# Kernel optimization log

Measured on AMD Instinct MI355X. Metric: run time of the kernel, lower is better.

The kernel has to match this reference:

```python
"""Hybrid streaming-encoder trunk: 4 post-norm (DeepNorm) residual layers over a shared
residual stream, interleaving two chunk-causal token mixers.

  layer i uses mixer (i mod 2):
    0 -> A: chunked softmax attention with a learned clipped relative-position bias
            (each frame reads its own 64-frame chunk and the previous 8 chunks)
    1 -> B: forgetting attention (FoX): softmax logits + sum_{s<j<=t} log f_j,
            per-frame causal, swept in 128-query blocks
  Each mixer branch is widened Mamba-block style: its single input projection
  yields q | k | v | z, and the attention output is multiplied by SiLU(z)
  before the output projection. There is no separate channel mixer.
  x <- LayerNorm(alpha * x + mixer(x)),  alpha = (2*DEPTH)^(1/4).

Inputs:  x (BATCH, SEQ, D_MODEL) float32 plus per-layer parameters.
Output:  (BATCH, SEQ, D_MODEL).
"""
import math
import jax, jax.numpy as jnp
from jax import lax

D_MODEL = 1024
BATCH = 8
SEQ = 8192
DEPTH = 4

CHUNK = 64
N_PAST_CHUNKS = 8
N_MIXERS = 2
N_HEADS = 16
HEAD_DIM = 64
MIX_WIDTH = N_HEADS * HEAD_DIM
MAX_REL = 128
Q_BLOCK = 128
N_A_LAYERS = (DEPTH + N_MIXERS - 1) // N_MIXERS
N_B_LAYERS = DEPTH // N_MIXERS
LN_EPS = 1e-5
NEG_INF = -1e30
DEEPNORM_ALPHA = (2.0 * DEPTH) ** 0.25
DEEPNORM_BETA = (8.0 * DEPTH) ** -0.25


def layer_norm(x, g, b):
    xf = x.astype(jnp.float32)
    mu = jnp.mean(xf, axis=-1, keepdims=True)
    var = jnp.mean(jnp.square(xf - mu), axis=-1, keepdims=True)
    y = (xf - mu) * lax.rsqrt(var + LN_EPS) * g.astype(jnp.float32) + b.astype(jnp.float32)
    return y.astype(x.dtype)


def split_heads(t):
    b, s, _ = t.shape
    return t.reshape(b, s, N_HEADS, HEAD_DIM).transpose(0, 2, 1, 3)


def merge_heads(t):
    b, h, s, d = t.shape
    return t.transpose(0, 2, 1, 3).reshape(b, s, h * d)


def chunk_relpos_attention(q, k, v, rel_bias):
    """q,k,v: (B,H,S,dh); rel_bias: (H, 2*MAX_REL+1). Each chunk attends to the
    gathered band of its own chunk plus the N_PAST_CHUNKS previous chunks."""
    b, h, s, d = q.shape
    n_chunks = s // CHUNK
    pad = N_PAST_CHUNKS * CHUNK
    band = (N_PAST_CHUNKS + 1) * CHUNK
    kp = jnp.pad(k, ((0, 0), (0, 0), (pad, 0), (0, 0)))
    vp = jnp.pad(v, ((0, 0), (0, 0), (pad, 0), (0, 0)))
    qi = jnp.arange(CHUNK)[:, None]
    kj = jnp.arange(band)[None, :]
    rel_idx = jnp.clip(qi - kj + pad, -MAX_REL, MAX_REL) + MAX_REL
    bias = rel_bias.astype(jnp.float32)[:, rel_idx]
    scale = 1.0 / math.sqrt(d)

    def one_chunk(c):
        start = c * CHUNK
        qc = lax.dynamic_slice_in_dim(q, start, CHUNK, axis=2)
        kc = lax.dynamic_slice_in_dim(kp, start, band, axis=2)
        vc = lax.dynamic_slice_in_dim(vp, start, band, axis=2)
        logits = jnp.einsum('bhqd,bhkd->bhqk', qc, kc).astype(jnp.float32) * scale + bias
        valid = (start - pad + jnp.arange(band)) >= 0
        logits = jnp.where(valid[None, None, None, :], logits, NEG_INF)
        p = jax.nn.softmax(logits, axis=-1).astype(v.dtype)
        return jnp.einsum('bhqk,bhkd->bhqd', p, vc)

    out = lax.map(one_chunk, jnp.arange(n_chunks))
    return out.transpose(1, 2, 0, 3, 4).reshape(b, h, s, d)


def forgetting_attention(q, k, v, log_f):
    """q,k,v: (B,H,S,dh); log_f: (B,H,S) float32 log forget gates.
    logit[t,s] = q_t.k_s/sqrt(dh) + F[t] - F[s], F = cumsum(log f), s <= t."""
    b, h, s, d = q.shape
    n_blocks = s // Q_BLOCK
    cum_f = jnp.cumsum(log_f, axis=-1)
    q_blocks = q.reshape(b, h, n_blocks, Q_BLOCK, d).transpose(2, 0, 1, 3, 4)
    f_blocks = cum_f.reshape(b, h, n_blocks, Q_BLOCK).transpose(2, 0, 1, 3)
    kpos = jnp.arange(s)
    scale = 1.0 / math.sqrt(d)

    def one_block(args):
        qb, fb, blk = args
        qpos = blk * Q_BLOCK + jnp.arange(Q_BLOCK)
        logits = jnp.einsum('bhqd,bhkd->bhqk', qb, k).astype(jnp.float32) * scale
        logits = logits + fb[..., :, None] - cum_f[..., None, :]
        mask = kpos[None, :] <= qpos[:, None]
        logits = jnp.where(mask[None, None], logits, NEG_INF)
        p = jax.nn.softmax(logits, axis=-1).astype(v.dtype)
        return jnp.einsum('bhqk,bhkd->bhqd', p, v)

    out = lax.map(one_block, (q_blocks, f_blocks, jnp.arange(n_blocks)))
    return out.transpose(1, 2, 0, 3, 4).reshape(b, h, s, d)


def mixer_a(x, w_in, rel_bias, w_out):
    h = x @ w_in
    q, k, v, z = jnp.split(h, 4, axis=-1)
    o = merge_heads(chunk_relpos_attention(split_heads(q), split_heads(k), split_heads(v), rel_bias))
    return (o * jax.nn.silu(z)) @ w_out


def mixer_b(x, w_in, w_f, b_f, w_out):
    h = x @ w_in
    q, k, v, z = jnp.split(h, 4, axis=-1)
    log_f = jax.nn.log_sigmoid((x @ w_f + b_f).astype(jnp.float32))
    log_f = log_f.transpose(0, 2, 1)
    o = merge_heads(forgetting_attention(split_heads(q), split_heads(k), split_heads(v), log_f))
    return (o * jax.nn.silu(z)) @ w_out


def _in_proj(key, n):
    w = jax.random.normal(key, (n, D_MODEL, 4 * MIX_WIDTH), jnp.float32) * D_MODEL ** -0.5
    col_scale = jnp.concatenate([
        jnp.ones((2 * MIX_WIDTH,), jnp.float32),
        jnp.full((MIX_WIDTH,), DEEPNORM_BETA, jnp.float32),
        jnp.ones((MIX_WIDTH,), jnp.float32)])
    return w * col_scale


def _out_proj(key, n):
    return jax.random.normal(key, (n, MIX_WIDTH, D_MODEL), jnp.float32) * (MIX_WIDTH ** -0.5) * DEEPNORM_BETA


def setup_inputs(seed: int = 0) -> dict:
    key = jax.random.key(seed)
    ks = jax.random.split(key, 10)
    x = jax.random.normal(ks[0], (BATCH, SEQ, D_MODEL), jnp.float32)
    w_in_a = _in_proj(ks[1], N_A_LAYERS)
    rel_bias_a = jax.random.normal(ks[2], (N_A_LAYERS, N_HEADS, 2 * MAX_REL + 1), jnp.float32) * 0.1
    w_out_a = _out_proj(ks[3], N_A_LAYERS)
    w_in_b = _in_proj(ks[4], N_B_LAYERS)
    w_f_b = jax.random.normal(ks[5], (N_B_LAYERS, D_MODEL, N_HEADS), jnp.float32) * D_MODEL ** -0.5
    b_f_b = 2.0 + 0.5 * jax.random.normal(ks[6], (N_B_LAYERS, N_HEADS), jnp.float32)
    w_out_b = _out_proj(ks[7], N_B_LAYERS)
    ln_g = 1.0 + 0.05 * jax.random.normal(ks[8], (DEPTH, D_MODEL), jnp.float32)
    ln_b = 0.02 * jax.random.normal(ks[9], (DEPTH, D_MODEL), jnp.float32)
    return {"x": x, "w_in_a": w_in_a, "rel_bias_a": rel_bias_a, "w_out_a": w_out_a,
            "w_in_b": w_in_b, "w_f_b": w_f_b, "b_f_b": b_f_b, "w_out_b": w_out_b,
            "ln_g": ln_g, "ln_b": ln_b}


def reference(x, w_in_a, rel_bias_a, w_out_a, w_in_b, w_f_b, b_f_b, w_out_b, ln_g, ln_b):
    for i in range(DEPTH):
        j = i // N_MIXERS
        if i % N_MIXERS == 0:
            y = mixer_a(x, w_in_a[j], rel_bias_a[j], w_out_a[j])
        else:
            y = mixer_b(x, w_in_b[j], w_f_b[j], b_f_b[j], w_out_b[j])
        x = layer_norm(DEEPNORM_ALPHA * x + y, ln_g[i], ln_b[i])
    return x
```

## Files before the change

kernel.hip:

```cpp
#include <hip/hip_runtime.h>
#include <hip/hip_cooperative_groups.h>
#include <cstdio>
#include <cstdint>
namespace cg = cooperative_groups;

typedef unsigned short bf16_t;
typedef short bf16x8 __attribute__((ext_vector_type(8)));
typedef float f32x4 __attribute__((ext_vector_type(4)));
typedef float f32x16 __attribute__((ext_vector_type(16)));
typedef unsigned u32x4 __attribute__((ext_vector_type(4)));
typedef unsigned u32x2 __attribute__((ext_vector_type(2)));

constexpr int DM = 1024, NB = 8, SEQ = 8192, MTOK = NB * SEQ, NH = 16, DEPTH = 4;
constexpr float LN_EPS = 1e-5f;
constexpr float ALPHA = 1.681792830507429f;
constexpr float LOG2E = 1.4426950408889634f;
constexpr int LDS_BYTES = 131072;

constexpr size_t WS_XB = 0;
constexpr size_t WS_QKVZ = WS_XB + (size_t)MTOK * 1024 * 2;
constexpr size_t WS_VT = WS_QKVZ + (size_t)MTOK * 4096 * 2;
constexpr size_t WS_G = WS_VT + (size_t)MTOK * 1024 * 2;
constexpr size_t WS_WIN = WS_G + (size_t)MTOK * 1024 * 2;
constexpr size_t WS_WOUT = WS_WIN + (size_t)DEPTH * 4096 * 1024 * 2;
constexpr size_t WS_F = WS_WOUT + (size_t)DEPTH * 1024 * 1024 * 2;
constexpr size_t WS_NRM = WS_F + (size_t)NB * NH * SEQ * 4;
constexpr size_t WS_CTR = WS_NRM + (size_t)2 * 1024 * 128 * 4;
constexpr size_t WS_STATS = WS_CTR + 256;
constexpr size_t WS_END = WS_STATS + (size_t)MTOK * 2 * 4;

extern __shared__ __attribute__((aligned(16))) unsigned char g_shm[];

struct Params {
    const float* x; const float* w_in_a; const float* rel_bias_a; const float* w_out_a;
    const float* w_in_b; const float* w_f_b; const float* b_f_b; const float* w_out_b;
    const float* ln_g; const float* ln_b;
    float* out; unsigned char* ws;
};

typedef __bf16 bf16x2_t __attribute__((ext_vector_type(2)));
typedef float f32x2_t __attribute__((ext_vector_type(2)));
__device__ __forceinline__ unsigned cvt_pk_bf16(float lo, float hi) { const f32x2_t v = {lo, hi}; const bf16x2_t r = __builtin_convertvector(v, bf16x2_t); return __builtin_bit_cast(unsigned, r); }
__device__ __forceinline__ float ld_coh(const float* p) { return __hip_atomic_load(p, __ATOMIC_RELAXED, __HIP_MEMORY_SCOPE_AGENT); }
template <int CTRL> __device__ __forceinline__ float dpp_f(float v) { return __int_as_float(__builtin_amdgcn_update_dpp(0, __float_as_int(v), CTRL, 0xf, 0xf, false)); }
__device__ __forceinline__ float bf_lo(unsigned u) { return __uint_as_float(u << 16); }
__device__ __forceinline__ float bf_hi(unsigned u) { return __uint_as_float(u & 0xffff0000u); }

#define LAS __attribute__((address_space(3)))
constexpr int BK = 64, HALF = 128, HTB = HALF * BK * 2, GK = 1024;
__device__ __forceinline__ int lds_byte(int r, int c) { const int st = (r >> 4) * 2 + (c >> 5), rr = r & 15, cc = c & 31, ob = rr * 64 + cc * 2; return st * 1024 + (ob ^ (((ob >> 9) & 1) << 5)); }
__device__ __forceinline__ void stage_rc(int b, int& R, int& C) { const int st = b / 1024, sb = b % 1024, swz = sb ^ (((sb >> 9) & 1) << 5); R = (st >> 1) * 16 + swz / 64; C = (st & 1) * 32 + (swz % 64) / 2; }
__device__ __forceinline__ int perm32(int rho) { const int n = rho >> 4, i = rho & 15; return 8 * (i >> 2) + 4 * n + (i & 3); }

__device__ __forceinline__ void tile_map(int L, int nM, int nN, int& pm, int& pn) {
    const int nwg = nM * nN; int wgid = L;
    { const int q = nwg / 8, r = nwg % 8, xcd = wgid % 8, off = wgid / 8; wgid = (xcd < r ? xcd * (q + 1) : r * (q + 1) + (xcd - r) * q) + off; }
    const int nig = 8 * nN, gid = wgid / nig, fm = gid * 8, gsz = (nM - fm) < 8 ? (nM - fm) : 8;
    pm = fm + ((wgid % nig) % gsz); pn = (wgid % nig) / gsz;
}

struct Unit { int pm, pn; };
constexpr size_t TSTEP = (size_t)256 * GK * 2;
struct Sched {
    int mode;
    const char* XB; const char* W; int G, c;
    __device__ __forceinline__ bool next(int i, Unit& u) const {
        if (mode == 1) { const int panel = c + (i >> 2) * G; if (panel >= 256) return false; u.pm = panel; u.pn = i & 3; return true; }
        const long L = (long)i * G + c; if (L >= 4096) return false;
        tile_map((int)L, 256, 16, u.pm, u.pn); return true;
    }
    __device__ __forceinline__ bool vt(const Unit& u) const { return mode == 0 && u.pn >= 8 && u.pn < 12; }
    __device__ __forceinline__ const char* pA(const Unit& u) const { return vt(u) ? W + (size_t)u.pn * TSTEP : XB + (size_t)u.pm * TSTEP; }
    __device__ __forceinline__ const char* pB(const Unit& u) const { return vt(u) ? XB + (size_t)u.pm * TSTEP : W + (size_t)u.pn * TSTEP; }
};
struct Epi {
    int mode; bf16_t* QKVZ; bf16_t* VT; const float* xin; float* of; float* nrm;
    const float* stats; const float* gp; const float* bp;
    __device__ __forceinline__ void operator()(const f32x4 (&acc)[2][2][4][2], const Unit& u, int wr, int wc, int fr, int fq) const {
        if (mode == 0) {
            bf16_t* ob; long ldo;
            if (u.pn >= 8 && u.pn < 12) { ob = VT + ((long)((u.pm >> 5) * 1024 + (u.pn - 8) * 256)) * SEQ + (u.pm & 31) * 256; ldo = SEQ; }
            else { ob = QKVZ + (long)u.pm * 256 * 4096 + u.pn * 256; ldo = 4096; }
            if (nrm && u.pn < 8) {
                const int which = u.pn >> 2, pnl = u.pn & 3;
#pragma unroll
                for (int ai = 0; ai < 2; ++ai)
#pragma unroll
                    for (int bj = 0; bj < 2; ++bj) {
                        float mx = 0.f;
#pragma unroll
                        for (int m = 0; m < 4; ++m) {
                            const f32x4 v0 = acc[ai][bj][m][0], v1 = acc[ai][bj][m][1];
                            float s = (v0[0] * v0[0] + v0[1] * v0[1]) + (v0[2] * v0[2] + v0[3] * v0[3]) + (v1[0] * v1[0] + v1[1] * v1[1]) + (v1[2] * v1[2] + v1[3] * v1[3]);
                            s += __shfl_xor(s, 16); s += __shfl_xor(s, 32);
                            mx = fmaxf(mx, s);
                        }
                        mx = fmaxf(mx, dpp_f<0xB1>(mx)); mx = fmaxf(mx, dpp_f<0x4E>(mx)); mx = fmaxf(mx, dpp_f<0x141>(mx)); mx = fmaxf(mx, dpp_f<0x140>(mx));
                        if (fr == 0 && fq == 0) nrm[((long)which * 1024 + (u.pm * 4 + 2 * ai + wr)) * 32 + pnl * 8 + 4 * bj + wc] = mx * 1.02f;
                    }
            }
#pragma unroll
            for (int ai = 0; ai < 2; ++ai)
#pragma unroll
                for (int m = 0; m < 4; ++m) {
                    bf16_t* rp = ob + (long)(ai * HALF + wr * 64 + m * 16 + fr) * ldo + wc * 32 + fq * 8;
#pragma unroll
                    for (int bj = 0; bj < 2; ++bj) {
                        const f32x4 v0 = acc[ai][bj][m][0], v1 = acc[ai][bj][m][1];
                        u32x4 w; w.x = cvt_pk_bf16(v0[0], v0[1]); w.y = cvt_pk_bf16(v0[2], v0[3]); w.z = cvt_pk_bf16(v1[0], v1[1]); w.w = cvt_pk_bf16(v1[2], v1[3]);
                        *(u32x4*)(rp + bj * HALF) = w;
                    }
                }
        } else {
            const long o = (long)u.pm * 256 * 1024 + u.pn * 256;
            f32x4 gv[2][2], bv[2][2];
#pragma unroll
            for (int bj = 0; bj < 2; ++bj)
#pragma unroll
                for (int n = 0; n < 2; ++n) {
                    gv[bj][n] = (f32x4){1.f, 1.f, 1.f, 1.f}; bv[bj][n] = (f32x4){0.f, 0.f, 0.f, 0.f};
                    if (stats) { gv[bj][n] = *(const f32x4*)(gp + u.pn * 256 + wc * 32 + fq * 8 + bj * HALF + n * 4); bv[bj][n] = *(const f32x4*)(bp + u.pn * 256 + wc * 32 + fq * 8 + bj * HALF + n * 4); }
                }
#pragma unroll
            for (int ai = 0; ai < 2; ++ai)
#pragma unroll
                for (int m = 0; m < 4; ++m) {
                    const int row = u.pm * 256 + ai * HALF + wr * 64 + m * 16 + fr;
                    const long ro = o + (long)(ai * HALF + wr * 64 + m * 16 + fr) * 1024 + wc * 32 + fq * 8;
                    float mu = 0.f, rs = 1.f;
                    if (stats) { mu = stats[2 * row]; rs = stats[2 * row + 1]; }
#pragma unroll
                    for (int bj = 0; bj < 2; ++bj)
#pragma unroll
                        for (int n = 0; n < 2; ++n) {
                            f32x4 xv = *(const f32x4*)(xin + ro + bj * HALF + n * 4);
                            if (stats) xv = (xv - mu) * rs * gv[bj][n] + bv[bj][n];
                            const f32x4 r = xv * ALPHA + acc[ai][bj][m][n];
                            *(f32x4*)(of + ro + bj * HALF + n * 4) = r;
                        }
                }
        }
    }
};

__device__ __forceinline__ void gemm_phase(LAS unsigned char* lds, const Sched& S, const Epi& E) {
    int tid = threadIdx.x; asm volatile("" : "+v"(tid));
    const int wid = __builtin_amdgcn_readfirstlane(tid >> 6), lane = tid & 63, wr = wid >> 2, wc = wid & 3, fr = lane & 15, fq = lane >> 4;
    constexpr int K = GK, nt = K / BK;
    unsigned voffA[2], voffB[2];
#pragma unroll
    for (int i = 0; i < 2; ++i) { int R, C; stage_rc(tid * 16 + i * 8192, R, C); const int Rb = (R & ~31) + perm32(R & 31);
        voffA[i] = (unsigned)(R * K + C) * 2u; voffB[i] = (unsigned)(Rb * K + C) * 2u; }
    constexpr size_t kstep = (size_t)(BK * 2);
    constexpr size_t hstep = (size_t)HALF * K * 2;
    const unsigned ldsw = (unsigned)wid * 1024u;
    const int aoff = lds_byte(wr * 64 + fr, fq * 8), boff = lds_byte(wc * 32 + fr, fq * 8);
#define PG8_SA(b, h) (((b) * 2 + (h)) * HTB)
#define PG8_SB(b, h) ((4 + (b) * 2 + (h)) * HTB)
#define PG8_STAGE(bufoff, gbase, voff) do { _Pragma("unroll") for (int _i = 0; _i < 2; ++_i) \
        __builtin_amdgcn_global_load_lds((const unsigned*)((const char*)(gbase) + (voff)[_i]), (LAS unsigned*)(lds + (bufoff) + ldsw + _i * 8192), 16, 0, 0); } while (0)
#define PG8_LDA(dst, b, h) do { _Pragma("unroll") for (int m = 0; m < 4; ++m) _Pragma("unroll") for (int k = 0; k < 2; ++k) dst[m][k] = *(const LAS bf16x8*)(lds + PG8_SA(b, h) + aoff + m * 2048 + k * 1024); } while (0)
#define PG8_LDB(dst, b, h) do { _Pragma("unroll") for (int n = 0; n < 2; ++n) _Pragma("unroll") for (int k = 0; k < 2; ++k) dst[n][k] = *(const LAS bf16x8*)(lds + PG8_SB(b, h) + boff + n * 2048 + k * 1024); } while (0)
#define PG8_MMA(ai, bj, At, Bt) do { __builtin_amdgcn_s_setprio(1); _Pragma("unroll") for (int m = 0; m < 4; ++m) _Pragma("unroll") for (int n = 0; n < 2; ++n) _Pragma("unroll") for (int k = 0; k < 2; ++k) \
        acc[ai][bj][m][n] = __builtin_amdgcn_mfma_f32_16x16x32_bf16(Bt[n][k], At[m][k], acc[ai][bj][m][n], 0, 0, 0); __builtin_amdgcn_s_setprio(0); } while (0)
#define PG8_WAIT_V(n) asm volatile("s_waitcnt vmcnt(" #n ")" ::: "memory")
#define PG8_WAIT_L(n) asm volatile("s_waitcnt lgkmcnt(" #n ")" ::: "memory")
#define PG8_BAR __builtin_amdgcn_s_barrier()
#define PG8_SCHED __builtin_amdgcn_sched_barrier(0)
    Unit cur, nxt; int ui = 0;
    if (!S.next(0, cur)) return;
    f32x4 acc[2][2][4][2];
#pragma unroll
    for (int a = 0; a < 2; ++a)
#pragma unroll
        for (int b = 0; b < 2; ++b)
#pragma unroll
            for (int m = 0; m < 4; ++m)
#pragma unroll
                for (int n = 0; n < 2; ++n) acc[a][b][m][n] = (f32x4){0.f, 0.f, 0.f, 0.f};
    bf16x8 At[4][2], B0[2][2], B1[2][2];
    const char* cA = S.pA(cur); const char* cB = S.pB(cur);
    PG8_STAGE(PG8_SB(0, 0), cB, voffB); PG8_STAGE(PG8_SB(0, 1), cB + hstep, voffB); PG8_STAGE(PG8_SA(0, 0), cA, voffA); PG8_STAGE(PG8_SA(0, 1), cA + hstep, voffA);
    if (wr == 1) PG8_BAR;
    PG8_WAIT_V(2); PG8_BAR;
    PG8_STAGE(PG8_SB(1, 0), cB + kstep, voffB); PG8_STAGE(PG8_SA(1, 0), cA + kstep, voffA); PG8_STAGE(PG8_SB(1, 1), cB + hstep + kstep, voffB);
    PG8_WAIT_V(6); PG8_BAR;
    for (;;) {
        const bool has_next = S.next(ui + 1, nxt);
        const char* nA = has_next ? S.pA(nxt) : cA; const char* nB = has_next ? S.pB(nxt) : cB;
        for (int t = 0; t < nt; t += 2) {
            const bool last = (t == nt - 2);
            const char* a1 = cA + (size_t)(t + 1) * kstep;
            const char* a2 = last ? nA : cA + (size_t)(t + 2) * kstep; const char* b2 = last ? nB : cB + (size_t)(t + 2) * kstep;
            const char* a3 = a2 + kstep; const char* b3 = b2 + kstep;
            PG8_LDB(B0, 0, 0); PG8_LDB(B1, 0, 1); PG8_SCHED; PG8_LDA(At, 0, 0); PG8_STAGE(PG8_SA(1, 1), a1 + hstep, voffA);
            PG8_WAIT_V(8); PG8_WAIT_L(0); PG8_BAR; PG8_MMA(0, 0, At, B0); PG8_MMA(0, 1, At, B1); PG8_BAR; PG8_SCHED;
            PG8_LDA(At, 0, 1); PG8_STAGE(PG8_SB(0, 0), b2, voffB); PG8_STAGE(PG8_SB(0, 1), b2 + hstep, voffB); PG8_STAGE(PG8_SA(0, 0), a2, voffA);
            PG8_WAIT_V(8); PG8_WAIT_L(0); PG8_BAR; PG8_MMA(1, 0, At, B0); PG8_MMA(1, 1, At, B1); PG8_BAR; PG8_SCHED;
            PG8_LDB(B0, 1, 0); PG8_LDB(B1, 1, 1); PG8_SCHED; PG8_LDA(At, 1, 0); PG8_STAGE(PG8_SA(0, 1), a2 + hstep, voffA);
            PG8_WAIT_V(8); PG8_WAIT_L(0); PG8_BAR; PG8_MMA(0, 0, At, B0); PG8_MMA(0, 1, At, B1); PG8_BAR; PG8_SCHED;
            PG8_LDA(At, 1, 1); PG8_STAGE(PG8_SB(1, 0), b3, voffB); PG8_STAGE(PG8_SB(1, 1), b3 + hstep, voffB); PG8_STAGE(PG8_SA(1, 0), a3, voffA);
            PG8_WAIT_V(8); PG8_WAIT_L(0); PG8_BAR; PG8_MMA(1, 0, At, B0); PG8_MMA(1, 1, At, B1); PG8_BAR; PG8_SCHED;
        }
        if (wr == 0) PG8_BAR;
        E(acc, cur, wr, wc, fr, fq);
        if (!has_next) break;
#pragma unroll
        for (int a = 0; a < 2; ++a)
#pragma unroll
            for (int b = 0; b < 2; ++b)
#pragma unroll
                for (int m = 0; m < 4; ++m)
#pragma unroll
                    for (int n = 0; n < 2; ++n) acc[a][b][m][n] = (f32x4){0.f, 0.f, 0.f, 0.f};
        cur = nxt; cA = nA; cB = nB; ++ui;
        if (wr == 1) PG8_BAR;
    }
    PG8_WAIT_V(0);
    PG8_BAR;
#undef PG8_SA
#undef PG8_SB
#undef PG8_STAGE
#undef PG8_LDA
#undef PG8_LDB
#undef PG8_MMA
}

constexpr int KROW = 144, VROW = 136;
constexpr int L_KB = 0, L_VB = 2 * 64 * KROW, L_FB = L_VB + 2 * 64 * VROW, L_RELB = L_FB + 512, L_OST = L_RELB + 1280, L_UW = L_OST + 8 * 32 * KROW, L_ATT_END = L_UW + 8 * 128 * 4;
static_assert(L_ATT_END <= LDS_BYTES, "lds");
constexpr float TH_DEFER = 8.0f;
constexpr float PRUNE_NAT = 60.0f;

template <int MODE>
__device__ __forceinline__ void attn_unit(const bf16_t* __restrict__ QKVZ, const bf16_t* __restrict__ VT, const float* __restrict__ aux,
                                          bf16_t* __restrict__ G, int b, int h, int qb, int jlo, const float* __restrict__ nrm) {
    unsigned char* lds = g_shm;
    int tid = threadIdx.x; asm volatile("" : "+v"(tid));
    const int w = tid >> 6, lane = tid & 63, q = lane & 31, hh = lane >> 5;
    const int r0 = qb * 256 + w * 32, t = r0 + q;
    const int jhi = qb * 4 + 3, cw = qb * 4 + (w >> 1);
    const int lrow = tid >> 3, lch = tid & 7;
    const bf16_t* kbase = QKVZ + ((long)(b * SEQ + lrow)) * 4096 + 1024 + h * 64 + lch * 8;
    const bf16_t* vbase = VT + ((long)((b * NH + h) * 64 + lrow)) * SEQ + lch * 8;
    const float* fbase = aux + (long)(b * NH + h) * SEQ;
    constexpr float SC = 0.125f * LOG2E;

    __syncthreads();
    bf16x8 qf[4];
    {
        const bf16_t* qp = QKVZ + ((long)(b * SEQ + t)) * 4096 + h * 64 + hh * 8;
#pragma unroll
        for (int ks = 0; ks < 4; ++ks) qf[ks] = *(const bf16x8*)(qp + ks * 16);
    }
    float Ft = 0.f;
    if (MODE == 1) Ft = fbase[t] * LOG2E;
    u32x4 k0r, v0r, k1r, v1r, k2r, v2r; float f0r = 0.f, f1r = 0.f, f2r = 0.f;
    k0r = *(const u32x4*)(kbase + (long)jhi * 64 * 4096);       v0r = *(const u32x4*)(vbase + jhi * 64);
    k1r = *(const u32x4*)(kbase + (long)(jhi - 1) * 64 * 4096); v1r = *(const u32x4*)(vbase + (jhi - 1) * 64);
    k2r = *(const u32x4*)(kbase + (long)(jhi - 2) * 64 * 4096); v2r = *(const u32x4*)(vbase + (jhi - 2) * 64);
    if (MODE == 1) { if (tid < 64) { f0r = fbase[jhi * 64 + tid]; f1r = fbase[(jhi - 1) * 64 + tid]; f2r = fbase[(jhi - 2) * 64 + tid]; } }
    u32x4 zpre[4];
#pragma unroll
    for (int i = 0; i < 4; ++i) zpre[i] = *(const u32x4*)(QKVZ + (long)(b * SEQ + r0 + (lane >> 3) + 8 * i) * 4096 + 3072 + h * 64 + (lane & 7) * 8);
    if (MODE == 1) {
        int* JL = (int*)(lds + L_RELB);
        const float* NQ = nrm + ((long)(b * 128)) * 32 + 2 * h;
        const float* NK = nrm + ((long)(1024 + b * 128)) * 32 + 2 * h;
        float Qa = 0.f, Qb = 0.f, Bd = 0.f;
#pragma unroll
        for (int i = 0; i < 4; ++i) { Qa = fmaxf(Qa, sqrtf(ld_coh(NQ + (4 * qb + i) * 32))); Qb = fmaxf(Qb, sqrtf(ld_coh(NQ + (4 * qb + i) * 32 + 1))); }
#pragma unroll
        for (int i = 0; i < 4; ++i) Bd = fmaxf(Bd, Qa * sqrtf(ld_coh(NK + (4 * qb + i) * 32)) + Qb * sqrtf(ld_coh(NK + (4 * qb + i) * 32 + 1)));
        if (tid == 0) *JL = 4 * qb;
        __syncthreads();
        if (tid < 4 * qb) {
            const float Bj = Qa * sqrtf(ld_coh(NK + tid * 32)) + Qb * sqrtf(ld_coh(NK + tid * 32 + 1));
            const float Dj = ld_coh(fbase + 256 * qb) - ld_coh(fbase + 64 * tid + 63);
            if (!((Bj + Bd) * 0.125f + Dj < -PRUNE_NAT)) atomicMin(JL, tid);
        }
        __syncthreads();
        jlo = *JL;
        float* UW = (float*)(lds + L_UW) + w * 128;
        const float qa = sqrtf(ld_coh(NQ + cw * 32)), qbb = sqrtf(ld_coh(NQ + cw * 32 + 1));
        const float Fr0 = ld_coh(fbase + r0);
        for (int jr = lane; jr < cw - jlo; jr += 64) {
            const int j = jlo + jr;
            const float ka = sqrtf(ld_coh(NK + j * 32)), kb = sqrtf(ld_coh(NK + j * 32 + 1));
            UW[jr] = (qa * ka + qbb * kb) * SC + (Fr0 - ld_coh(fbase + 64 * j + 63)) * LOG2E;
        }
    }
    if (MODE == 0) { if (tid < 288) { int rl = 192 - tid; rl = rl < -128 ? -128 : (rl > 128 ? 128 : rl); ((float*)(lds + L_RELB))[tid] = aux[h * 257 + rl + 128] * LOG2E; } }

    f32x16 O0, O1;
#pragma unroll
    for (int i = 0; i < 16; ++i) { O0[i] = 0.f; O1[i] = 0.f; }
    float m_run = 0.f, l_run = 0.f, m_min = -1e30f;
    bool first = true;

    auto LOADT = [&](u32x4& kr, u32x4& vr, float& fr_, int jj) __attribute__((always_inline)) {
        if (jj >= jlo) {
            kr = *(const u32x4*)(kbase + (long)jj * 64 * 4096);
            vr = *(const u32x4*)(vbase + jj * 64);
            if (MODE == 1) { if (tid < 64) fr_ = fbase[jj * 64 + tid]; }
        }
    };
    auto STEP = [&](u32x4& kreg, u32x4& vreg, float& freg, int j) __attribute__((always_inline)) {
        const int buf = (jhi - j) & 1;
        unsigned char* KB = lds + L_KB + buf * 64 * KROW;
        unsigned char* VB = lds + L_VB + buf * 64 * VROW;
        float* FB = (float*)(lds + L_FB + buf * 256);
        *(u32x4*)(KB + lrow * KROW + lch * 16) = kreg;
        *(u32x2*)(VB + lrow * VROW + lch * 16) = (u32x2){vreg.x, vreg.y};
        *(u32x2*)(VB + lrow * VROW + lch * 16 + 8) = (u32x2){vreg.z, vreg.w};
        if (MODE == 1) { if (tid < 64) FB[tid] = freg * LOG2E; }
        __syncthreads();
        LOADT(kreg, vreg, freg, j - 3);
        bool active;
        if (MODE == 0) active = (j >= cw - 8 && j <= cw);
        else {
            active = (j <= cw);
            if (j < cw) { const float ub = ((const float*)(lds + L_UW))[w * 128 + (j - jlo)]; if (ub - m_min < -PRUNE_NAT * LOG2E) active = false; }
        }
        if (active) {
            f32x16 s0, s1;
#pragma unroll
            for (int i = 0; i < 16; ++i) { s0[i] = 0.f; s1[i] = 0.f; }
#pragma unroll
            for (int ks = 0; ks < 4; ++ks) {
                const bf16x8 k0 = *(const bf16x8*)(KB + q * KROW + (16 * ks + 8 * hh) * 2);
                const bf16x8 k1 = *(const bf16x8*)(KB + (32 + q) * KROW + (16 * ks + 8 * hh) * 2);
                s0 = __builtin_amdgcn_mfma_f32_32x32x16_bf16(k0, qf[ks], s0, 0, 0, 0);
                s1 = __builtin_amdgcn_mfma_f32_32x32x16_bf16(k1, qf[ks], s1, 0, 0, 0);
            }
            if (MODE == 0) {
                const float* RB = (const float*)(lds + L_RELB);
                if (r0 - (64 * j + 63) >= 128) {
                    const float cb = RB[64] - m_run;
#pragma unroll
                    for (int i = 0; i < 16; ++i) { s0[i] = s0[i] * SC + cb; s1[i] = s1[i] * SC + cb; }
                } else {
                    const float* Rp = RB + (192 - (t - 64 * j - 4 * hh));
#pragma unroll
                    for (int i = 0; i < 16; ++i) {
                        s0[i] = s0[i] * SC + (Rp[(i & 3) + 8 * (i >> 2)] - m_run);
                        s1[i] = s1[i] * SC + (Rp[(i & 3) + 8 * (i >> 2) + 32] - m_run);
                    }
                }
            } else {
                const bool diag = (j == cw);
                const float base = Ft - m_run;
#pragma unroll
                for (int g = 0; g < 4; ++g) {
                    const f32x4 f0 = *(const f32x4*)(FB + 8 * g + 4 * hh);
                    const f32x4 f1 = *(const f32x4*)(FB + 32 + 8 * g + 4 * hh);
#pragma unroll
                    for (int e = 0; e < 4; ++e) {
                        const int i = 4 * g + e;
                        float x0 = s0[i] * SC + (base - f0[e]);
                        float x1 = s1[i] * SC + (base - f1[e]);
                        if (diag) {
                            const int sp = 64 * j + 8 * g + 4 * hh + e;
                            if (sp > t) x0 = -1e30f;
                            if (sp + 32 > t) x1 = -1e30f;
                        }
                        s0[i] = x0; s1[i] = x1;
                    }
                }
            }
            float mx = s0[0];
#pragma unroll
            for (int i = 1; i < 16; ++i) mx = fmaxf(mx, s0[i]);
#pragma unroll
            for (int i = 0; i < 16; ++i) mx = fmaxf(mx, s1[i]);
            if (first || __any(mx > TH_DEFER)) {
                mx = fmaxf(mx, __shfl_xor(mx, 32));
                float d;
                if (first) { d = mx; }
                else {
                    d = fmaxf(mx, 0.f);
                    const float al = __builtin_amdgcn_exp2f(-d);
                    l_run *= al;
#pragma unroll
                    for (int i = 0; i < 16; ++i) { O0[i] *= al; O1[i] *= al; }
                }
                m_run += d;
#pragma unroll
                for (int i = 0; i < 16; ++i) { s0[i] -= d; s1[i] -= d; }
                first = false;
                if (MODE == 1) {
                    float mm = m_run;
#pragma unroll
                    for (int o = 32; o >= 1; o >>= 1) mm = fminf(mm, __shfl_xor(mm, o));
                    m_min = mm;
                }
            }
            float ps = 0.f;
#pragma unroll
            for (int i = 0; i < 16; ++i) { s0[i] = __builtin_amdgcn_exp2f(s0[i]); s1[i] = __builtin_amdgcn_exp2f(s1[i]); ps += s0[i] + s1[i]; }
            l_run += ps;
#pragma unroll
            for (int s = 0; s < 4; ++s) {
                u32x4 pw;
                if (s < 2) { pw.x = cvt_pk_bf16(s0[8 * s + 0], s0[8 * s + 1]); pw.y = cvt_pk_bf16(s0[8 * s + 2], s0[8 * s + 3]); pw.z = cvt_pk_bf16(s0[8 * s + 4], s0[8 * s + 5]); pw.w = cvt_pk_bf16(s0[8 * s + 6], s0[8 * s + 7]); }
                else { const int sp = s - 2; pw.x = cvt_pk_bf16(s1[8 * sp + 0], s1[8 * sp + 1]); pw.y = cvt_pk_bf16(s1[8 * sp + 2], s1[8 * sp + 3]); pw.z = cvt_pk_bf16(s1[8 * sp + 4], s1[8 * sp + 5]); pw.w = cvt_pk_bf16(s1[8 * sp + 6], s1[8 * sp + 7]); }
                const bf16x8 pf = __builtin_bit_cast(bf16x8, pw);
                {
                    const u32x2 lo = *(const u32x2*)(VB + q * VROW + (16 * s + 4 * hh) * 2);
                    const u32x2 hi = *(const u32x2*)(VB + q * VROW + (16 * s + 8 + 4 * hh) * 2);
                    const bf16x8 vf = __builtin_bit_cast(bf16x8, ((u32x4){lo.x, lo.y, hi.x, hi.y}));
                    O0 = __builtin_amdgcn_mfma_f32_32x32x16_bf16(vf, pf, O0, 0, 0, 0);
                }
                {
                    const u32x2 lo = *(const u32x2*)(VB + (32 + q) * VROW + (16 * s + 4 * hh) * 2);
                    const u32x2 hi = *(const u32x2*)(VB + (32 + q) * VROW + (16 * s + 8 + 4 * hh) * 2);
                    const bf16x8 vf = __builtin_bit_cast(bf16x8, ((u32x4){lo.x, lo.y, hi.x, hi.y}));
                    O1 = __builtin_amdgcn_mfma_f32_32x32x16_bf16(vf, pf, O1, 0, 0, 0);
                }
            }
        }
    };
    for (int j = jhi; j >= jlo; j -= 3) {
        STEP(k0r, v0r, f0r, j);
        if (j - 1 >= jlo) STEP(k1r, v1r, f1r, j - 1);
        if (j - 2 >= jlo) STEP(k2r, v2r, f2r, j - 2);
    }
    const float lt = l_run + __shfl_xor(l_run, 32);
    const float inv = 1.0f / lt;
    unsigned char* OST = lds + L_OST + w * 32 * KROW;
#pragma unroll
    for (int g = 0; g < 4; ++g) {
        u32x2 w0, w1;
        w0.x = cvt_pk_bf16(O0[4 * g + 0] * inv, O0[4 * g + 1] * inv); w0.y = cvt_pk_bf16(O0[4 * g + 2] * inv, O0[4 * g + 3] * inv);
        w1.x = cvt_pk_bf16(O1[4 * g + 0] * inv, O1[4 * g + 1] * inv); w1.y = cvt_pk_bf16(O1[4 * g + 2] * inv, O1[4 * g + 3] * inv);
        *(u32x2*)(OST + q * KROW + (8 * g + 4 * hh) * 2) = w0;
        *(u32x2*)(OST + q * KROW + (32 + 8 * g + 4 * hh) * 2) = w1;
    }
    __syncthreads();
#pragma unroll
    for (int i = 0; i < 4; ++i) {
        const int row = (lane >> 3) + 8 * i, ch = lane & 7;
        const u32x4 o8 = *(const u32x4*)(OST + row * KROW + ch * 16);
        const long tok = (long)(b * SEQ + r0 + row);
        const u32x4 z8 = zpre[i];
        u32x4 r8;
#pragma unroll
        for (int e = 0; e < 4; ++e) {
            const unsigned ou = o8[e], zu = z8[e];
            const float z0 = bf_lo(zu), z1 = bf_hi(zu);
            const float g0 = bf_lo(ou) * z0 / (1.0f + __expf(-z0));
            const float g1 = bf_hi(ou) * z1 / (1.0f + __expf(-z1));
            r8[e] = cvt_pk_bf16(g0, g1);
        }
        *(u32x4*)(G + tok * 1024 + h * 64 + ch * 8) = r8;
    }
}

__device__ __forceinline__ void transpose_w(const float* __restrict__ src, int N, bf16_t* __restrict__ dst, int tile) {
    float* T = (float*)g_shm;
    int tid = threadIdx.x; asm volatile("" : "+v"(tid));
    const int ntn = N / 64, kt = tile / ntn, ntl = tile % ntn, k0 = kt * 64, n0 = ntl * 64;
    __syncthreads();
#pragma unroll
    for (int e = 0; e < 8; ++e) { const int idx = tid + 512 * e, kk = idx >> 6, nn = idx & 63; T[kk * 65 + nn] = src[(long)(k0 + kk) * N + n0 + nn]; }
    __syncthreads();
#pragma unroll
    for (int e = 0; e < 4; ++e) { const int idx = tid + 512 * e, nn = idx >> 5, kp = idx & 31;
        *(unsigned*)(dst + (long)(n0 + nn) * 1024 + k0 + 2 * kp) = cvt_pk_bf16(T[(2 * kp) * 65 + nn], T[(2 * kp + 1) * 65 + nn]); }
}

__device__ __forceinline__ float log_sigmoid(float z) { return fminf(z, 0.f) - log1pf(expf(-fabsf(z))); }

__device__ __forceinline__ void ln_phase(float* __restrict__ io, bf16_t* __restrict__ XB, const float* __restrict__ g, const float* __restrict__ bta,
                                         const float* __restrict__ wf, const float* __restrict__ bf, float* __restrict__ LOGF,
                                         float* __restrict__ stats, const bool write_x) {
    int tid = threadIdx.x; asm volatile("" : "+v"(tid));
    const int w = tid >> 6, lane = tid & 63;
    f32x4* WF = (f32x4*)g_shm;
    if (wf) {
        __syncthreads();
        for (int idx = tid; idx < 4096; idx += 512) {
            const int ln = idx & 63, hq = (idx >> 6) & 3, ie = idx >> 8, k = 4 * (ln + 64 * (ie >> 2)) + (ie & 3);
            WF[idx] = *(const f32x4*)(wf + k * 16 + 4 * hq);
        }
        __syncthreads();
    }
    f32x4 gv[4], bv[4];
#pragma unroll
    for (int i = 0; i < 4; ++i) { gv[i] = *(const f32x4*)(g + 4 * (lane + 64 * i)); bv[i] = *(const f32x4*)(bta + 4 * (lane + 64 * i)); }
    const int G_ = gridDim.x, c_ = blockIdx.x;
    const int nri = (c_ < 256) ? ((256 - c_ + G_ - 1) / G_) * 32 : 0;
    auto row_of = [&](int ri) __attribute__((always_inline)) { return (c_ + (ri >> 5) * G_) * 256 + w + 8 * (ri & 31); };
    f32x4 nv[4];
    if (nri > 0) {
        const int row = row_of(0);
#pragma unroll
        for (int i = 0; i < 4; ++i) nv[i] = *(const f32x4*)(io + (long)row * 1024 + 4 * (lane + 64 * i));
    }
    for (int ri = 0; ri < nri; ++ri) {
        const int row = row_of(ri);
        float* rp = io + (long)row * 1024;
        f32x4 v[4];
#pragma unroll
        for (int i = 0; i < 4; ++i) v[i] = nv[i];
        if (ri + 1 < nri) {
            const int nrow = row_of(ri + 1);
#pragma unroll
            for (int i = 0; i < 4; ++i) nv[i] = *(const f32x4*)(io + (long)nrow * 1024 + 4 * (lane + 64 * i));
        }
        float s = 0.f;
#pragma unroll
        for (int i = 0; i < 4; ++i) s += (v[i][0] + v[i][1]) + (v[i][2] + v[i][3]);
#pragma unroll
        for (int o = 32; o >= 1; o >>= 1) s += __shfl_xor(s, o);
        const float mu = s * (1.0f / 1024.0f);
        float qs = 0.f;
#pragma unroll
        for (int i = 0; i < 4; ++i) { v[i] = v[i] - mu; qs += (v[i][0] * v[i][0] + v[i][1] * v[i][1]) + (v[i][2] * v[i][2] + v[i][3] * v[i][3]); }
#pragma unroll
        for (int o = 32; o >= 1; o >>= 1) qs += __shfl_xor(qs, o);
        const float rstd = 1.0f / sqrtf(qs * (1.0f / 1024.0f) + LN_EPS);
        if (!write_x && lane == 0) { stats[2 * row] = mu; stats[2 * row + 1] = rstd; }
#pragma unroll
        for (int i = 0; i < 4; ++i) {
            v[i] = v[i] * rstd * gv[i] + bv[i];
            if (write_x) *(f32x4*)(rp + 4 * (lane + 64 * i)) = v[i];
            if (XB) { u32x2 pk; pk.x = cvt_pk_bf16(v[i][0], v[i][1]); pk.y = cvt_pk_bf16(v[i][2], v[i][3]);
                *(u32x2*)(XB + (long)row * 1024 + 4 * (lane + 64 * i)) = pk; }
        }
        if (wf) {
            float a[16];
#pragma unroll
            for (int c = 0; c < 16; ++c) a[c] = 0.f;
#pragma unroll
            for (int i = 0; i < 4; ++i)
#pragma unroll
                for (int e = 0; e < 4; ++e) {
                    const float xv = v[i][e];
#pragma unroll
                    for (int hq = 0; hq < 4; ++hq) {
                        const f32x4 w4 = WF[((i * 4 + e) * 4 + hq) * 64 + lane];
                        a[4 * hq + 0] += xv * w4[0]; a[4 * hq + 1] += xv * w4[1]; a[4 * hq + 2] += xv * w4[2]; a[4 * hq + 3] += xv * w4[3];
                    }
                }
#pragma unroll
            for (int i = 0; i < 8; ++i) { const bool up = (lane & 32) != 0; const float send = up ? a[i] : a[i + 8], keep = up ? a[i + 8] : a[i]; a[i] = keep + __shfl_xor(send, 32); }
#pragma unroll
            for (int i = 0; i < 4; ++i) { const bool up = (lane & 16) != 0; const float send = up ? a[i] : a[i + 4], keep = up ? a[i + 4] : a[i]; a[i] = keep + __shfl_xor(send, 16); }
#pragma unroll
            for (int i = 0; i < 2; ++i) { const bool up = (lane & 8) != 0; const float send = up ? a[i] : a[i + 2], keep = up ? a[i + 2] : a[i]; a[i] = keep + __shfl_xor(send, 8); }
            { const bool up = (lane & 4) != 0; const float send = up ? a[0] : a[1], keep = up ? a[1] : a[0]; a[0] = keep + __shfl_xor(send, 4); }
            a[0] += __shfl_xor(a[0], 2); a[0] += __shfl_xor(a[0], 1);
            if ((lane & 3) == 0) {
                const int hd = ((lane >> 5) & 1) * 8 + ((lane >> 4) & 1) * 4 + ((lane >> 3) & 1) * 2 + ((lane >> 2) & 1);
                const int bb = row / SEQ, ss = row % SEQ;
                LOGF[((long)(bb * NH + hd)) * SEQ + ss] = log_sigmoid(a[0] + bf[hd]);
            }
        }
    }
}

__device__ __forceinline__ void scan_phase(float* __restrict__ F) {
    float* red = (float*)g_shm;
    int tid = threadIdx.x; asm volatile("" : "+v"(tid));
    const int w = tid >> 6, lane = tid & 63;
    for (int bh = blockIdx.x; bh < NB * NH; bh += gridDim.x) {
        float* p = F + (long)bh * SEQ + tid * 16;
        f32x4 v[4];
#pragma unroll
        for (int i = 0; i < 4; ++i) v[i] = *(const f32x4*)(p + 4 * i);
        float run = 0.f;
#pragma unroll
        for (int i = 0; i < 4; ++i)
#pragma unroll
            for (int e = 0; e < 4; ++e) { run += v[i][e]; v[i][e] = run; }
        float inc = run;
#pragma unroll
        for (int o = 1; o < 64; o <<= 1) { const float y = __shfl_up(inc, o); if (lane >= o) inc += y; }
        __syncthreads();
        if (lane == 63) red[w] = inc;
        __syncthreads();
        float base = inc - run;
        for (int ww = 0; ww < w; ++ww) base += red[ww];
#pragma unroll
        for (int i = 0; i < 4; ++i) { v[i] = v[i] + base; *(f32x4*)(p + 4 * i) = v[i]; }
    }
}

__device__ __forceinline__ void grid_bar(unsigned* ctr, unsigned target) {
    __syncthreads();
    if (threadIdx.x == 0) {
        __builtin_amdgcn_fence(__ATOMIC_RELEASE, "agent");
        __hip_atomic_fetch_add(ctr, 1u, __ATOMIC_RELAXED, __HIP_MEMORY_SCOPE_AGENT);
        while (__hip_atomic_load(ctr, __ATOMIC_RELAXED, __HIP_MEMORY_SCOPE_AGENT) < target) __builtin_amdgcn_s_sleep(4);
        __builtin_amdgcn_fence(__ATOMIC_ACQUIRE, "agent");
    }
    __syncthreads();
}

__global__ void __launch_bounds__(512, 2) fwd_megakernel(Params p) {
    cg::grid_group grid = cg::this_grid();
    bf16_t* XB = (bf16_t*)(p.ws + WS_XB);
    bf16_t* QKVZ = (bf16_t*)(p.ws + WS_QKVZ);
    bf16_t* VT = (bf16_t*)(p.ws + WS_VT);
    bf16_t* G = (bf16_t*)(p.ws + WS_G);
    bf16_t* WIN = (bf16_t*)(p.ws + WS_WIN);
    bf16_t* WOUT = (bf16_t*)(p.ws + WS_WOUT);
    float* F = (float*)(p.ws + WS_F);
    float* NRM = (float*)(p.ws + WS_NRM);
    unsigned* CTR = (unsigned*)(p.ws + WS_CTR);
    float* STATS = (float*)(p.ws + WS_STATS);
    unsigned bar_gen = 0;
#define GRID_BAR() do { ++bar_gen; grid_bar(CTR, bar_gen * gridDim.x); } while (0)
    const int tid = threadIdx.x;
    LAS unsigned char* lds = (LAS unsigned char*)g_shm;

    if (blockIdx.x == 0 && tid == 0) __hip_atomic_store(CTR, 0u, __ATOMIC_RELAXED, __HIP_MEMORY_SCOPE_AGENT);
    {
        const long nvec = (long)MTOK * 1024 / 8;
#pragma unroll 4
        for (long i = (long)blockIdx.x * 512 + tid; i < nvec; i += (long)gridDim.x * 512) {
            const f32x4 a = *(const f32x4*)(p.x + i * 8), c = *(const f32x4*)(p.x + i * 8 + 4);
            u32x4 o; o.x = cvt_pk_bf16(a[0], a[1]); o.y = cvt_pk_bf16(a[2], a[3]); o.z = cvt_pk_bf16(c[0], c[1]); o.w = cvt_pk_bf16(c[2], c[3]);
            *(u32x4*)(XB + i * 8) = o;
        }
        for (int u = blockIdx.x; u < DEPTH * 1280; u += gridDim.x) {
            const int l = u / 1280, tl = u % 1280;
            if (tl < 1024) {
                const float* src = ((l & 1) ? p.w_in_b : p.w_in_a) + (long)(l >> 1) * 1024 * 4096;
                transpose_w(src, 4096, WIN + (long)l * 4096 * 1024, tl);
            } else {
                const float* src = ((l & 1) ? p.w_out_b : p.w_out_a) + (long)(l >> 1) * 1024 * 1024;
                transpose_w(src, 1024, WOUT + (long)l * 1024 * 1024, tl - 1024);
            }
        }
    }
    grid.sync();

#pragma unroll 1
    for (int layer = 0; layer < DEPTH; ++layer) {
        const bool isB = (layer & 1) != 0;
        const bf16_t* Wi = WIN + (long)layer * 4096 * 1024;
        const bf16_t* Wo = WOUT + (long)layer * 1024 * 1024;
        if (isB) scan_phase(F);
        {
            Sched S; S.mode = 0; S.XB = (const char*)XB; S.W = (const char*)Wi; S.G = gridDim.x; S.c = blockIdx.x;
            Epi E; E.mode = 0; E.QKVZ = QKVZ; E.VT = VT; E.xin = nullptr; E.of = nullptr; E.nrm = isB ? NRM : nullptr; E.stats = nullptr; E.gp = nullptr; E.bp = nullptr;
            __syncthreads();
            gemm_phase(lds, S, E);
        }
        GRID_BAR();
        for (int u = blockIdx.x; u < 4096; u += gridDim.x) {
            const int c = u & 255, i = u >> 8;
            int qb = c >> 3;
            if (isB && (i & 1)) qb = 31 - qb;
            const int b = c & 7, h = i;
            if (!isB) attn_unit<0>(QKVZ, VT, p.rel_bias_a + (long)(layer >> 1) * NH * 257, G, b, h, qb, (qb * 4 - 8) > 0 ? (qb * 4 - 8) : 0, nullptr);
            else attn_unit<1>(QKVZ, VT, F, G, b, h, qb, 0, NRM);
        }
        GRID_BAR();
        {
            Sched S; S.mode = 1; S.XB = (const char*)G; S.W = (const char*)Wo; S.G = gridDim.x; S.c = blockIdx.x;
            Epi E; E.mode = 1; E.QKVZ = nullptr; E.VT = nullptr; E.xin = (layer == 0) ? p.x : p.out; E.of = p.out; E.nrm = nullptr;
            E.stats = (layer == 0) ? nullptr : STATS; E.gp = p.ln_g + (layer > 0 ? layer - 1 : 0) * 1024; E.bp = p.ln_b + (layer > 0 ? layer - 1 : 0) * 1024;
            __syncthreads();
            gemm_phase(lds, S, E);
        }
        __syncthreads();
        {
            const bool nextB = (layer + 1 < DEPTH) && ((layer + 1) & 1);
            const int jn = (layer + 1) >> 1;
            ln_phase(p.out, (layer + 1 < DEPTH) ? XB : nullptr, p.ln_g + layer * 1024, p.ln_b + layer * 1024,
                     nextB ? p.w_f_b + (long)jn * 1024 * 16 : nullptr, nextB ? p.b_f_b + jn * 16 : nullptr, F, STATS, layer + 1 == DEPTH);
        }
        if (layer + 1 < DEPTH) GRID_BAR();
    }
}

extern "C" void kernel_launch(void* const* d_in, const int* in_sizes, int n_in, void* d_out, int out_size, void* d_ws, size_t ws_size, hipStream_t stream) {
    static int grid_blocks = 0;
    if (grid_blocks == 0) {
        if (ws_size < WS_END) { fprintf(stderr, "kernel_launch: workspace too small (%zu < %zu)\n", ws_size, (size_t)WS_END); grid_blocks = -1; return; }
        int dev = 0, cus = 0, per_cu = 0;
        hipGetDevice(&dev);
        hipDeviceGetAttribute(&cus, hipDeviceAttributeMultiprocessorCount, dev);
        hipFuncSetAttribute((const void*)fwd_megakernel, hipFuncAttributeMaxDynamicSharedMemorySize, LDS_BYTES);
        hipOccupancyMaxActiveBlocksPerMultiprocessor(&per_cu, (const void*)fwd_megakernel, 512, LDS_BYTES);
        if (per_cu < 1) { fprintf(stderr, "kernel_launch: occupancy query says %d blocks per CU\n", per_cu); per_cu = 1; }
        grid_blocks = cus * 1;
        (void)hipGetLastError();
    }
    if (grid_blocks < 0) return;
    Params p{};
    p.x = (const float*)d_in[0]; p.w_in_a = (const float*)d_in[1]; p.rel_bias_a = (const float*)d_in[2]; p.w_out_a = (const float*)d_in[3];
    p.w_in_b = (const float*)d_in[4]; p.w_f_b = (const float*)d_in[5]; p.b_f_b = (const float*)d_in[6]; p.w_out_b = (const float*)d_in[7];
    p.ln_g = (const float*)d_in[8]; p.ln_b = (const float*)d_in[9];
    p.out = (float*)d_out; p.ws = (unsigned char*)d_ws;
    void* args[] = {&p};
    hipError_t e = hipLaunchCooperativeKernel((const void*)fwd_megakernel, dim3(grid_blocks), dim3(512), args, LDS_BYTES, stream);
    if (e != hipSuccess) fprintf(stderr, "cooperative launch failed: %s (grid %d)\n", hipGetErrorString(e), grid_blocks);
}
```

Measured before the change: 5.564 ms.

## Replace flat grid barrier with hierarchical per-XCD two-level barrier

Replaces the single global atomic-counter grid barrier with a two-level barrier. Blocks first arrive on a per-XCD counter, and only the last block of each XCD touches a top-level counter, so contention on one shared atomic drops. Per-XCD block counts are discovered at runtime and cached in a small LDS slot. A spin-count timeout escape is added as a fallback. This adds complexity and extra LDS, and the timeout path could break correctness if it ever triggers.

Result: no change. 5.492 ms (-1.3%).

```diff
diff --git a/kernel.hip b/kernel.hip
--- a/kernel.hip
+++ b/kernel.hip
@@ -15,7 +15,8 @@
 constexpr float LN_EPS = 1e-5f;
 constexpr float ALPHA = 1.681792830507429f;
 constexpr float LOG2E = 1.4426950408889634f;
-constexpr int LDS_BYTES = 131072;
+constexpr int LDS_PHASE_BYTES = 131072;
+constexpr int LDS_BYTES = LDS_PHASE_BYTES + 16;
 
 constexpr size_t WS_XB = 0;
 constexpr size_t WS_QKVZ = WS_XB + (size_t)MTOK * 1024 * 2;
@@ -27,7 +28,8 @@
 constexpr size_t WS_NRM = WS_F + (size_t)NB * NH * SEQ * 4;
 constexpr size_t WS_CTR = WS_NRM + (size_t)2 * 1024 * 128 * 4;
 constexpr size_t WS_STATS = WS_CTR + 256;
-constexpr size_t WS_END = WS_STATS + (size_t)MTOK * 2 * 4;
+constexpr size_t WS_XBAR = WS_STATS + (size_t)MTOK * 2 * 4;
+constexpr size_t WS_END = WS_XBAR + 16384;
 
 extern __shared__ __attribute__((aligned(16))) unsigned char g_shm[];
 
@@ -228,7 +230,7 @@
 
 constexpr int KROW = 144, VROW = 136;
 constexpr int L_KB = 0, L_VB = 2 * 64 * KROW, L_FB = L_VB + 2 * 64 * VROW, L_RELB = L_FB + 512, L_OST = L_RELB + 1280, L_UW = L_OST + 8 * 32 * KROW, L_ATT_END = L_UW + 8 * 128 * 4;
-static_assert(L_ATT_END <= LDS_BYTES, "lds");
+static_assert(L_ATT_END <= LDS_PHASE_BYTES, "lds");
 constexpr float TH_DEFER = 8.0f;
 constexpr float PRUNE_NAT = 60.0f;
 
@@ -587,6 +589,67 @@
     }
 }
 
+#define XB_TMO      128
+#define XB_XCNT(j)  (256  + 64 * (j))
+#define XB_XSUB(j)  (1280 + 64 * (j))
+#define XB_XGEN(j)  (2304 + 64 * (j))
+#define XB_TOP      3328
+#define XB_TOPGEN   3392
+#define XCD_BAR_WORDS 3456
+#define XB_SPIN_CAP (1u << 18)
+__device__ __forceinline__ unsigned xb_ld(unsigned* p)              { return __hip_atomic_load(p, __ATOMIC_RELAXED, __HIP_MEMORY_SCOPE_AGENT); }
+__device__ __forceinline__ unsigned xb_add(unsigned* p, unsigned v) { return __hip_atomic_fetch_add(p, v, __ATOMIC_RELAXED, __HIP_MEMORY_SCOPE_AGENT); }
+__device__ __forceinline__ unsigned xb_xcc_id() { return (unsigned)__builtin_amdgcn_s_getreg((3 << 11) | 20) & 0xFu; }
+#define XB_SPIN(cond, bar) do { unsigned _sp = 0; while (cond) { __builtin_amdgcn_s_sleep(1); \
+    if ((++_sp & 255u) == 0u) { if (xb_ld(&(bar)[XB_TMO])) break; if (_sp > XB_SPIN_CAP) { atomicAdd(&(bar)[XB_TMO], 1u); break; } } } } while (0)
+struct XcdBarrier { unsigned* bar; unsigned x; volatile LAS unsigned* st; };
+__device__ __forceinline__ XcdBarrier xcd_barrier_post(unsigned* bar, volatile LAS unsigned* st) {
+    XcdBarrier b; b.bar = bar; b.x = xb_xcc_id(); b.st = st;
+    if (threadIdx.x == 0) (void)xb_add(&bar[XB_XCNT(b.x)], 1u);
+    return b;
+}
+__device__ __forceinline__ void xcd_barrier_complete(unsigned* bar, unsigned x, unsigned& nloc, unsigned& nx) {
+    const unsigned G = gridDim.x * gridDim.y * gridDim.z;
+    unsigned sum, cnt, mine, sp = 0u;
+    for (;;) {
+        sum = 0u; cnt = 0u; mine = 0u;
+#pragma unroll
+        for (unsigned j = 0; j < 16; ++j) { const unsigned c = xb_ld(&bar[XB_XCNT(j)]); sum += c; cnt += (c > 0u) ? 1u : 0u; mine = (j == x) ? c : mine; }
+        if (sum == G) break;
+        __builtin_amdgcn_s_sleep(1);
+        if ((++sp & 255u) == 0u) { if (xb_ld(&bar[XB_TMO])) break; if (sp > XB_SPIN_CAP) { atomicAdd(&bar[XB_TMO], 1u); break; } }
+    }
+    nloc = mine > 0u ? mine : 1u; nx = cnt > 0u ? cnt : 1u;
+}
+__device__ __forceinline__ void xcd_barrier(const XcdBarrier& b) {
+    asm volatile("s_waitcnt vmcnt(0)" ::: "memory");
+    __syncthreads();
+    if (threadIdx.x == 0) {
+        unsigned* bar = b.bar;
+        __builtin_amdgcn_s_waitcnt(0);
+        unsigned nloc = b.st[0], nx = b.st[1];
+        if (nloc == 0u) { xcd_barrier_complete(bar, b.x, nloc, nx); b.st[0] = nloc; b.st[1] = nx; }
+        const unsigned old = xb_add(&bar[XB_XSUB(b.x)], 1u);
+        const unsigned gen = old / nloc;
+        if (old + 1u == (gen + 1u) * nloc) {
+            __builtin_amdgcn_fence(__ATOMIC_RELEASE, "agent");
+            asm volatile("s_waitcnt vmcnt(0)" ::: "memory");
+            const unsigned og = xb_add(&bar[XB_TOP], 1u);
+            const unsigned tg = og / nx;
+            if (og + 1u == (tg + 1u) * nx) xb_add(&bar[XB_TOPGEN], 1u);
+            else XB_SPIN(xb_ld(&bar[XB_TOPGEN]) == tg, bar);
+            __builtin_amdgcn_fence(__ATOMIC_ACQUIRE, "agent");
+            xb_add(&bar[XB_XGEN(b.x)], 1u);
+            asm volatile("s_waitcnt vmcnt(0)" ::: "memory");
+        } else {
+            XB_SPIN(xb_ld(&bar[XB_XGEN(b.x)]) == gen, bar);
+            __builtin_amdgcn_fence(__ATOMIC_ACQUIRE, "agent");
+            asm volatile("s_waitcnt vmcnt(0)" ::: "memory");
+        }
+    }
+    __syncthreads();
+}
+
 __device__ __forceinline__ void grid_bar(unsigned* ctr, unsigned target) {
     __syncthreads();
     if (threadIdx.x == 0) {
@@ -611,11 +674,15 @@
     unsigned* CTR = (unsigned*)(p.ws + WS_CTR);
     float* STATS = (float*)(p.ws + WS_STATS);
     unsigned bar_gen = 0;
-#define GRID_BAR() do { ++bar_gen; grid_bar(CTR, bar_gen * gridDim.x); } while (0)
+#define GRID_BAR() xcd_barrier(xbar)
     const int tid = threadIdx.x;
     LAS unsigned char* lds = (LAS unsigned char*)g_shm;
 
-    if (blockIdx.x == 0 && tid == 0) __hip_atomic_store(CTR, 0u, __ATOMIC_RELAXED, __HIP_MEMORY_SCOPE_AGENT);
+    unsigned* XBAR = (unsigned*)(p.ws + WS_XBAR);
+    volatile LAS unsigned* xb_st = (volatile LAS unsigned*)((LAS unsigned char*)g_shm + LDS_PHASE_BYTES);
+    if (tid == 0) { xb_st[0] = 0u; xb_st[1] = 0u; }
+    if (blockIdx.x == 0) { for (int u = tid; u < XCD_BAR_WORDS; u += 512) __hip_atomic_store(XBAR + u, 0u, __ATOMIC_RELAXED, __HIP_MEMORY_SCOPE_AGENT); }
+    __syncthreads();
     {
         const long nvec = (long)MTOK * 1024 / 8;
 #pragma unroll 4
@@ -636,6 +703,7 @@
         }
     }
     grid.sync();
+    const XcdBarrier xbar = xcd_barrier_post(XBAR, xb_st);
 
 #pragma unroll 1
     for (int layer = 0; layer < DEPTH; ++layer) {
```
